# Optimization experiments

Measured on AMD Instinct MI355X. Metric: run time of the kernel, lower is better.

Reference implementation:

```python
import jax, jax.numpy as jnp
from jax import lax
import numpy as np

D_MODEL = 2048
BATCH = 4
SEQ = 4096
DEPTH = 4

CTX_LEN = 256
GRID_W = 64
EPS = 1e-6
F_MIN = 1e-30
N_MOD = 6

HEAD_DIM = 128
ATTN_HEADS = 8
ATTN_KV_HEADS = 2
ATTN_GROUP = ATTN_HEADS // ATTN_KV_HEADS
ATTN_Q_BLOCK = 128
ROPE_THETA = 10000.0
ATTN_Q_W = ATTN_HEADS * HEAD_DIM
ATTN_KV_W = ATTN_KV_HEADS * HEAD_DIM

HG_HEADS = 4
HG_DK = 128
HG_DV = 128
HG_CHUNK = 16
HG_K_W = HG_HEADS * HG_DK
HG_V_W = HG_HEADS * HG_DV

SG_GROUPS = 4
SG_DIM = 128
SG_CHUNK = 128
SG_W = SG_GROUPS * SG_DIM

D_MIX = ATTN_Q_W + HG_V_W + SG_W
IN_SIZES = (ATTN_Q_W, ATTN_KV_W, ATTN_KV_W, HG_K_W, HG_K_W, HG_K_W, HG_V_W, HG_V_W, SG_W, SG_W)
IN_COLS = 5120

D_FF = 5632
CONV_W = 3


def rms_norm(x, g):
    xf = x.astype(jnp.float32)
    y = xf * lax.rsqrt(jnp.mean(xf * xf, axis=-1, keepdims=True) + EPS)
    return (y * g.astype(jnp.float32)).astype(x.dtype)


def axial_rope_tables(n_tokens):
    rows = n_tokens // GRID_W
    row = jnp.repeat(jnp.arange(rows, dtype=jnp.float32), GRID_W)
    col = jnp.tile(jnp.arange(GRID_W, dtype=jnp.float32), rows)
    n_freq = HEAD_DIM // 4
    inv = ROPE_THETA ** (-jnp.arange(n_freq, dtype=jnp.float32) / n_freq)
    ang = jnp.concatenate([row[:, None] * inv, col[:, None] * inv], axis=-1)
    return jnp.cos(ang), jnp.sin(ang)


def apply_rope(x, cos, sin):
    xf = x.astype(jnp.float32).reshape(*x.shape[:-1], HEAD_DIM // 2, 2)
    x1, x2 = xf[..., 0], xf[..., 1]
    cs, sn = cos[None, :, None, :], sin[None, :, None, :]
    out = jnp.stack([x1 * cs - x2 * sn, x1 * sn + x2 * cs], axis=-1)
    return out.reshape(x.shape).astype(x.dtype)


def gqa_softmax(q, k, v):
    s = jnp.einsum('bqkgd,bskd->bkgqs', q, k).astype(jnp.float32) * (HEAD_DIM ** -0.5)
    p = jax.nn.softmax(s, axis=-1).astype(v.dtype)
    return jnp.einsum('bkgqs,bskd->bqkgd', p, v)


def latent_attention(q, k_all, v_all):
    B, T, H, Dh = q.shape
    nb = T // ATTN_Q_BLOCK
    qb = q.reshape(B, nb, ATTN_Q_BLOCK, ATTN_KV_HEADS, ATTN_GROUP, Dh).transpose(1, 0, 2, 3, 4, 5)
    o = lax.map(lambda qblk: gqa_softmax(qblk, k_all, v_all), qb)
    return o.transpose(1, 0, 2, 3, 4, 5).reshape(B, T, H * Dh)


def context_attention(q, k, v):
    B, L, H, Dh = q.shape
    o = gqa_softmax(q.reshape(B, L, ATTN_KV_HEADS, ATTN_GROUP, Dh), k, v)
    return o.reshape(B, L, H * Dh)


def hgrn_lower_bounds(lb_param):
    p = jax.nn.softmax(lb_param.astype(jnp.float32), axis=1)
    return jnp.cumsum(p, axis=1) - p[:, :1]


def hgrn2_gates(f_raw, lb):
    z = f_raw.astype(jnp.float32)
    lb = lb.reshape(HG_HEADS, HG_DK)
    f = lb + (1.0 - lb) * jax.nn.sigmoid(z)
    log_f = jnp.log(jnp.maximum(f, F_MIN))
    k = (1.0 - lb) * jax.nn.sigmoid(-z)
    return log_f, k


def gla_chunkwise(q, k, v, log_f, s0):
    B, T, H, K = q.shape
    V = v.shape[-1]
    C = HG_CHUNK
    N = T // C
    q, k, log_f = [a.reshape(B, N, C, H, K) for a in (q, k, log_f)]
    v = v.reshape(B, N, C, H, V)
    b = jnp.cumsum(log_f, axis=2)
    tri = jnp.tril(jnp.ones((C, C), dtype=bool))[None, None, :, :, None, None]
    diff = b[:, :, :, None] - b[:, :, None, :]
    decay = jnp.where(tri, jnp.exp(jnp.where(tri, diff, 0.0)), 0.0)
    scores = jnp.einsum('bnthk,bnshk,bntshk->bnhts', q, k, decay)
    o_intra = jnp.einsum('bnhts,bnshv->bnthv', scores, v)
    b_last = b[:, :, -1]
    q_dec = q * jnp.exp(b)
    k_dec = k * jnp.exp(b_last[:, :, None] - b)

    def step(S, xs):
        qd, kd, vv, dl = xs
        o = jnp.einsum('bthk,bhkv->bthv', qd, S)
        S = S * dl[..., None] + jnp.einsum('bthk,bthv->bhkv', kd, vv)
        return S, o

    xs = tuple(jnp.moveaxis(a, 1, 0) for a in (q_dec, k_dec, v, jnp.exp(b_last)))
    s_fin, o_inter = lax.scan(step, s0, xs)
    o = o_intra + jnp.moveaxis(o_inter, 0, 1)
    return o.reshape(B, T, H, V), s_fin


def hgrn2_direction(q_l, i_l, f_l, q_c, i_c, f_c, lb):
    B = q_l.shape[0]
    s0 = jnp.zeros((B, HG_HEADS, HG_DK, HG_DV), jnp.float32)
    logf_c, k_c = hgrn2_gates(f_c, lb)
    o_c, s_ctx = gla_chunkwise(q_c, k_c, i_c, logf_c, s0)
    logf_l, k_l = hgrn2_gates(f_l, lb)
    o_l, _ = gla_chunkwise(q_l, k_l, i_l, logf_l, s_ctx)
    return o_l, o_c


def spatial_gating(u, v, norm_g, w_s, b_s):
    B, T, _ = u.shape
    N = T // SG_CHUNK
    u = jax.nn.gelu(u)
    v = rms_norm(jax.nn.gelu(v).reshape(B, T, SG_GROUPS, SG_DIM), norm_g.reshape(SG_GROUPS, SG_DIM))
    v = v.reshape(B, N, SG_CHUNK, SG_GROUPS, SG_DIM)
    mixed = jnp.einsum('gts,bnsgd->bntgd', w_s, v) + b_s.T[:, :, None]
    return u * mixed.reshape(B, T, SG_W)


def conv_ffn(h, w_up, conv_w, conv_b, w_down):
    T = h.shape[1]
    up = h @ w_up
    pad = jnp.pad(up, ((0, 0), (CONV_W // 2, CONV_W // 2), (0, 0)))
    y = conv_b + sum(pad[:, j:j + T] * conv_w[j] for j in range(CONV_W))
    gate, val = jnp.split(y, 2, axis=-1)
    return (jax.nn.silu(gate) * val) @ w_down


def token_mixers(h, hc, w_in, q_g, k_g, lb_f, lb_b, hg_g, sg_g, sg_w, sg_b, cos, sin, need_ctx):
    B, T, _ = h.shape
    L = hc.shape[1]
    splits = np.cumsum(IN_SIZES)[:-1].tolist()
    (aq, ak, av, hq, hff, hfb, hi, hgt, su, sv) = jnp.split(h @ w_in, splits, axis=-1)
    (aqc, akc, avc, hqc, hffc, hfbc, hic, hgtc, suc, svc) = jnp.split(hc @ w_in, splits, axis=-1)

    q = apply_rope(rms_norm(aq.reshape(B, T, ATTN_HEADS, HEAD_DIM), q_g), cos, sin)
    k = apply_rope(rms_norm(ak.reshape(B, T, ATTN_KV_HEADS, HEAD_DIM), k_g), cos, sin)
    v = av.reshape(B, T, ATTN_KV_HEADS, HEAD_DIM)
    kc = rms_norm(akc.reshape(B, L, ATTN_KV_HEADS, HEAD_DIM), k_g)
    vc = avc.reshape(B, L, ATTN_KV_HEADS, HEAD_DIM)
    attn = latent_attention(q, jnp.concatenate([k, kc], axis=1), jnp.concatenate([v, vc], axis=1))

    def heads(a, d):
        return a.astype(jnp.float32).reshape(a.shape[0], a.shape[1], -1, d)
    flip = lambda a: jnp.flip(a, axis=1)
    q_l, i_l = jax.nn.silu(heads(hq, HG_DK)), heads(hi, HG_DV)
    q_c, i_c = jax.nn.silu(heads(hqc, HG_DK)), heads(hic, HG_DV)
    ff_l, fb_l, ff_c, fb_c = heads(hff, HG_DK), heads(hfb, HG_DK), heads(hffc, HG_DK), heads(hfbc, HG_DK)
    o_f, oc_f = hgrn2_direction(q_l, i_l, ff_l, q_c, i_c, ff_c, lb_f)
    o_b, oc_b = hgrn2_direction(flip(q_l), flip(i_l), flip(fb_l), flip(q_c), flip(i_c), flip(fb_c), lb_b)
    hg_out = (rms_norm(o_f + flip(o_b), hg_g).reshape(B, T, HG_V_W)
              * jax.nn.silu(hgt.astype(jnp.float32))).astype(h.dtype)

    sg = spatial_gating(su, sv, sg_g, sg_w, sg_b)

    mix = jnp.concatenate([attn, hg_out, sg], axis=-1)
    if not need_ctx:
        return mix, None
    qc = rms_norm(aqc.reshape(B, L, ATTN_HEADS, HEAD_DIM), q_g)
    attn_c = context_attention(qc, kc, vc)
    hg_c = (rms_norm(oc_f + flip(oc_b), hg_g).reshape(B, L, HG_V_W)
            * jax.nn.silu(hgtc.astype(jnp.float32))).astype(hc.dtype)
    sg_c = spatial_gating(suc, svc, sg_g, sg_w, sg_b)
    mix_c = jnp.concatenate([attn_c, hg_c, sg_c], axis=-1)
    return mix, mix_c


def setup_inputs(seed: int = 0) -> dict:
    key = jax.random.key(seed)
    ks = jax.random.split(key, 24)
    nrm = lambda k, shape, s: jax.random.normal(k, shape, jnp.float32) * s
    L = DEPTH
    return {
        "x": nrm(ks[0], (BATCH, SEQ, D_MODEL), 1.0),
        "c": nrm(ks[1], (BATCH, D_MODEL), 1.0),
        "ctx": nrm(ks[2], (BATCH, CTX_LEN, D_MODEL), 1.0),
        "c_ctx": nrm(ks[3], (D_MODEL,), 1.0),
        "w_ada": nrm(ks[4], (L, D_MODEL, N_MOD * D_MODEL), 0.5 * D_MODEL ** -0.5),
        "b_ada": nrm(ks[5], (L, N_MOD * D_MODEL), 0.02),
        "norm1_g": 1.0 + nrm(ks[6], (L, D_MODEL), 0.02),
        "w_in": nrm(ks[7], (L, D_MODEL, IN_COLS), D_MODEL ** -0.5),
        "q_norm_g": 1.0 + nrm(ks[8], (L, HEAD_DIM), 0.02),
        "k_norm_g": 1.0 + nrm(ks[9], (L, HEAD_DIM), 0.02),
        "hg_lower_bounds": nrm(ks[10], (2, L, HG_K_W), 0.1),
        "hg_norm_g": 1.0 + nrm(ks[11], (L, HG_DV), 0.02),
        "sg_norm_g": 1.0 + nrm(ks[12], (L, SG_W), 0.02),
        "sg_w": nrm(ks[13], (L, SG_GROUPS, SG_CHUNK, SG_CHUNK), SG_CHUNK ** -0.5),
        "sg_b": 1.0 + nrm(ks[14], (L, SG_GROUPS, SG_CHUNK), 0.02),
        "w_out": nrm(ks[15], (L, D_MIX, D_MODEL), D_MIX ** -0.5),
        "norm2_g": 1.0 + nrm(ks[16], (L, D_MODEL), 0.02),
        "w_up": nrm(ks[17], (L, D_MODEL, 2 * D_FF), D_MODEL ** -0.5),
        "conv_w": nrm(ks[18], (L, CONV_W, 2 * D_FF), CONV_W ** -0.5),
        "conv_b": nrm(ks[19], (L, 2 * D_FF), 0.02),
        "w_down": nrm(ks[20], (L, D_FF, D_MODEL), D_FF ** -0.5),
        "final_norm_g": 1.0 + nrm(ks[21], (D_MODEL,), 0.02),
    }


def reference(x, c, ctx, c_ctx, w_ada, b_ada, norm1_g, w_in, q_norm_g, k_norm_g,
              hg_lower_bounds, hg_norm_g, sg_norm_g, sg_w, sg_b, w_out,
              norm2_g, w_up, conv_w, conv_b, w_down, final_norm_g):
    B, T, _ = x.shape
    cos, sin = axial_rope_tables(T)
    lbs = hgrn_lower_bounds(hg_lower_bounds)
    silu_c = jax.nn.silu(c)
    silu_cc = jax.nn.silu(c_ctx)
    cx = ctx
    for l in range(DEPTH):
        need_ctx = l < DEPTH - 1
        mod = (silu_c @ w_ada[l] + b_ada[l]).reshape(B, N_MOD, 1, D_MODEL)
        mod_c = (silu_cc @ w_ada[l] + b_ada[l]).reshape(N_MOD, D_MODEL)

        h = rms_norm(x, norm1_g[l]) * (1.0 + mod[:, 1]) + mod[:, 0]
        hc = rms_norm(cx, norm1_g[l]) * (1.0 + mod_c[1]) + mod_c[0]
        mix, mix_c = token_mixers(h, hc, w_in[l], q_norm_g[l], k_norm_g[l], lbs[0, l], lbs[1, l],
                                  hg_norm_g[l], sg_norm_g[l], sg_w[l], sg_b[l], cos, sin, need_ctx)
        x = x + mod[:, 2] * (mix @ w_out[l])

        h2 = rms_norm(x, norm2_g[l]) * (1.0 + mod[:, 4]) + mod[:, 3]
        x = x + mod[:, 5] * conv_ffn(h2, w_up[l], conv_w[l], conv_b[l], w_down[l])

        if need_ctx:
            cx = cx + mod_c[2] * (mix_c @ w_out[l])
            hc2 = rms_norm(cx, norm2_g[l]) * (1.0 + mod_c[4]) + mod_c[3]
            cx = cx + mod_c[5] * conv_ffn(hc2, w_up[l], conv_w[l], conv_b[l], w_down[l])
    return rms_norm(x, final_norm_g)
```

## Files before the change

kernel.hip:

```cpp
#include <hip/hip_runtime.h>
#include <cstdio>
#include <cstdint>
#ifndef MK_ONE_LAUNCH
#define MK_ONE_LAUNCH 1
#endif
namespace pg8 {
#define PG8_LAS __attribute__((address_space(3)))
typedef unsigned short bf16_t;
typedef short bf16x8 __attribute__((ext_vector_type(8)));
typedef float f32x4 __attribute__((ext_vector_type(4)));
typedef unsigned u32x4 __attribute__((ext_vector_type(4)));
constexpr int BM = 256, BK = 64, HALF = 128, HTB = HALF * BK * 2  , STAGE_BYTES = 8 * HTB, NXCD = 8, WGM = 8;

__host__ __device__ __forceinline__ int lds_byte(int r, int c) { const int st = (r >> 4) * 2 + (c >> 5), rr = r & 15, cc = c & 31, ob = rr * 64 + cc * 2; return st * 1024 + (ob ^ (((ob >> 9) & 1) << 5)); }
__host__ __device__ __forceinline__ void stage_rc(int b, int& R, int& C) { const int st = b / 1024, sb = b % 1024, swz = sb ^ (((sb >> 9) & 1) << 5); R = (st >> 1) * 16 + swz / 64; C = (st & 1) * 32 + (swz % 64) / 2; }
__host__ __device__ __forceinline__ int perm32(int rho) { const int n = rho >> 4, i = rho & 15; return 8 * (i >> 2) + 4 * n + (i & 3); }

struct Unit { int pm, pn; };
struct Gemm { const bf16_t* A; const bf16_t* Bt; int M, N, K; };

struct StaticOrder {
    int nM, nN, nwg, G, c;
    __host__ __device__ void init(int M, int N, int G_, int c_) { nM = M / BM; nN = N / BM; nwg = nM * nN; G = G_; c = c_; }
    __host__ __device__ bool next(int i, Unit& u) const {
// ... 118 lines not shown
            PG8_LDB(B1, 0, 1); PG8_STAGE(PG8_SB(0, 0), b2, voffB);
            PG8_BAR; PG8_WAIT_L(0); PG8_MMA(0, 1, At, B1); PG8_BAR;
            PG8_LDA(At, 0, 1); PG8_STAGE(PG8_SA(0, 0), a2, voffA);
            PG8_BAR; PG8_WAIT_L(0); PG8_MMA(1, 0, At, B0); PG8_BAR; PG8_SCHED;
            PG8_STAGE(PG8_SB(0, 1), b2 + hstep, voffB);
            PG8_WAIT_V(6); PG8_BAR; PG8_MMA(1, 1, At, B1); PG8_BAR;
            PG8_LDB(B0, 1, 0); PG8_SCHED; PG8_LDA(At, 1, 0); PG8_STAGE(PG8_SA(0, 1), a2 + hstep, voffA);
            PG8_WAIT_L(8); PG8_BAR; PG8_WAIT_L(0); PG8_MMA(0, 0, At, B0); PG8_BAR; PG8_SCHED;
            PG8_LDB(B1, 1, 1); PG8_STAGE(PG8_SB(1, 0), b3, voffB);
            PG8_BAR; PG8_WAIT_L(0); PG8_MMA(0, 1, At, B1); PG8_BAR;
            PG8_LDA(At, 1, 1); PG8_STAGE(PG8_SA(1, 0), a3, voffA);
            PG8_BAR; PG8_WAIT_L(0); PG8_MMA(1, 0, At, B0); PG8_BAR; PG8_SCHED;
            PG8_STAGE(PG8_SB(1, 1), b3 + hstep, voffB);
            PG8_WAIT_V(6); PG8_BAR; PG8_MMA(1, 1, At, B1); PG8_BAR;
            }
        }
        if constexpr (ALIGN_EPI) { if (wr == 0) PG8_BAR; }
        if constexpr (!Epi::AFTER_DRAIN) { E(acc, cur, wr, wc, fr, fq); S.done(cur); }
        if (!has_next) break;
#pragma unroll
        for (int a = 0; a < 2; ++a)
#pragma unroll
            for (int b = 0; b < 2; ++b)
#pragma unroll
                for (int m = 0; m < 4; ++m)
#pragma unroll
                    for (int n = 0; n < 2; ++n) acc[a][b][m][n] = (f32x4){0.f, 0.f, 0.f, 0.f};
        cur = nxt; cA = nA; cB = nB; ++ui;
        if constexpr (ALIGN_EPI) { if (wr == 1) PG8_BAR; }
    }
    PG8_WAIT_V(0);
    if constexpr (!ALIGN_EPI) { if (wr == 0) PG8_BAR; }
    PG8_BAR;
    if constexpr (Epi::AFTER_DRAIN) { E.fused(acc, cur, wr, wc, fr, fq, lds, wid, lane); S.done(cur); }
#undef PG8_SA
#undef PG8_SB
#undef PG8_STAGE
#undef PG8_LDA
#undef PG8_LDB
#undef PG8_MMA
#undef PG8_WAIT_V
#undef PG8_WAIT_L
#undef PG8_BAR
#undef PG8_SCHED
}
}
constexpr int DM = 2048, NB = 4, SEQ = 4096, CTXL = 256, DEPTH = 4;
constexpr int TB = SEQ + CTXL;
constexpr int R = NB * TB;
constexpr int INC = 5120, DFF = 5632, UPC = 2 * DFF, NMODC = 6 * DM;
constexpr int C_AQ = 0, C_AK = 1024, C_AV = 1280, C_HQ = 1536, C_HFF = 2048, C_HFB = 2560, C_HI = 3072, C_HGT = 3584, C_SU = 4096, C_SV = 4608;
constexpr float EPS = 1e-6f;
constexpr int NWAVES = 8, NTHR = 512;
constexpr int NPHASE = 3 + 10 * DEPTH;

constexpr size_t MiB = 1u << 20;
constexpr size_t WS_CTL = 0, CTL_ZERO_BYTES = 4 * MiB;
constexpr size_t WS_MOD = 3 * MiB;
constexpr size_t WS_MISC = 1146 * MiB;
constexpr size_t WS_W = 4 * MiB, W_LAYER = 94 * MiB, W_IN = 0, W_OUT = 20 * MiB, W_UP = 28 * MiB, W_DN = 72 * MiB;
constexpr size_t WS_X = 380 * MiB;
constexpr size_t WS_H = 516 * MiB;
constexpr size_t WS_PROJ = 584 * MiB;
constexpr size_t WS_QN = 754 * MiB;
constexpr size_t WS_KN = 788 * MiB;
constexpr size_t WS_MIX = 797 * MiB;
constexpr size_t WS_HS = 865 * MiB;
constexpr size_t WS_HD = 897 * MiB;
constexpr size_t WS_HO = 898 * MiB;
constexpr size_t WS_UP = 584 * MiB;
constexpr size_t WS_ACT = 958 * MiB;
constexpr size_t WS_SWIN = 1 * MiB;
constexpr size_t WS_SWUP = WS_SWIN + 512 * 1024;
constexpr size_t WS_GS = 1145 * MiB;
constexpr size_t WS_END = 1147 * MiB;
constexpr size_t WS_RS = 65536;
static_assert(WS_RS + (size_t)2 * DEPTH * R * 4 <= WS_SWIN && WS_SWIN + (size_t)DEPTH * 5 * INC * 4 <= WS_SWUP && WS_SWUP + (size_t)DEPTH * 5 * UPC * 4 <= WS_MOD && WS_MOD + (size_t)DEPTH * 5 * NMODC * 4 <= CTL_ZERO_BYTES && WS_GS + (size_t)DEPTH * 2 * 5 * DM * 4 <= WS_MISC && WS_MISC + 65536 <= WS_END && WS_MOD + (size_t)DEPTH * 5 * NMODC * 4 <= WS_W, "ws map 4");
static_assert(WS_HO + (size_t)2 * R * 512 * 4 <= 966 * MiB && WS_UP + (size_t)R * UPC * 2 <= WS_ACT && WS_ACT + (size_t)R * DFF * 2 <= WS_GS, "ws map");
static_assert(WS_PROJ + (size_t)R * INC * 2 <= WS_QN && WS_QN + (size_t)R * 1024 * 2 <= WS_KN && WS_KN + (size_t)R * 256 * 2 <= WS_MIX && WS_MIX + (size_t)R * DM * 2 <= WS_HS, "ws map 2");
static_assert(WS_X + (size_t)R * DM * 4 <= WS_H && WS_H + (size_t)R * DM * 2 <= WS_PROJ && WS_W + DEPTH * W_LAYER <= WS_X, "ws map 3");
constexpr int CW_BAR = 4096;
constexpr int CW_Q0 = 64;

constexpr int RING_BYTES = 131072, LDSCTL_OFF = RING_BYTES, MISC_OFF = LDSCTL_OFF + 320, LDS_BYTES = 147456;

#define GAS __attribute__((address_space(1)))
#define LAS __attribute__((address_space(3)))
typedef unsigned short bf16;
typedef float v4f __attribute__((ext_vector_type(4)));
typedef unsigned v4u __attribute__((ext_vector_type(4)));
typedef unsigned v2u __attribute__((ext_vector_type(2)));
typedef float v2f __attribute__((ext_vector_type(2)));
typedef GAS unsigned gu32;
#define AS4 __attribute__((address_space(4)))
typedef const AS4 unsigned char* kptr_t;
#define LDS_WAIT() asm volatile("s_waitcnt lgkmcnt(0)" ::: "memory")
__device__ __forceinline__ float bf2f(unsigned u) { return __uint_as_float(u << 16); }
__device__ __forceinline__ unsigned f2bf(float f) { unsigned u = __float_as_uint(f); return (u + 0x7fffu + ((u >> 16) & 1u)) >> 16; }
__device__ __forceinline__ unsigned pk2(float lo, float hi) { return f2bf(lo) | (f2bf(hi) << 16); }
__device__ __forceinline__ unsigned cvtpk_rne(float lo, float hi) { unsigned r; asm volatile("v_cvt_pk_bf16_f32 %0, %1, %2" : "=v"(r) : "v"(lo), "v"(hi)); return r; }
__device__ __forceinline__ float dpp_f(float v, const int ctrl_unused) { return v; }
#define DPP_ADD(v, ctrl) ((v) + __builtin_bit_cast(float, __builtin_amdgcn_update_dpp(0, __builtin_bit_cast(int, (v)), (ctrl), 0xf, 0xf, false)))
__device__ __forceinline__ float wave_sum(float v) {
    v = DPP_ADD(v, 0xB1);
    v = DPP_ADD(v, 0x4E);
    v = DPP_ADD(v, 0x141);
    v = DPP_ADD(v, 0x140);
// ... 361 lines not shown
        }
    }
}
typedef short hbf16x8 __attribute__((ext_vector_type(8)));
__device__ __forceinline__ v4f mfma_bf(v4u a, v4u b, v4f c) { return __builtin_amdgcn_mfma_f32_16x16x32_bf16(__builtin_bit_cast(hbf16x8, a), __builtin_bit_cast(hbf16x8, b), c, 0, 0, 0); }
__device__ __forceinline__ unsigned cvtpk_hw(float lo, float hi) { unsigned r; asm volatile("v_cvt_pk_bf16_f32 %0, %1, %2" : "=v"(r) : "v"(lo), "v"(hi)); return r; }
constexpr int SG_PB = 272;
__device__ __forceinline__ void sg_unit(int b, int n, int g, int l, const bf16* PROJ, bf16* MIX, const float* sgg, const float* sgw, const float* sgb, LAS unsigned char* Vt, int tid, int lane, int wave) {
    const int row0 = b * TB + n * 128, c4 = lane >> 4, l15 = lane & 15;
    v4u wf[4];
    {   const float* W = sgw + ((size_t)(l * 4 + g) * 128 + 16 * wave + l15) * 128 + 8 * c4;
#pragma unroll
        for (int ks = 0; ks < 4; ++ks) { const v4f a0 = *(const v4f*)(W + 32 * ks), a1 = *(const v4f*)(W + 32 * ks + 4);
            wf[ks].x = cvtpk_hw(a0.x, a0.y); wf[ks].y = cvtpk_hw(a0.z, a0.w); wf[ks].z = cvtpk_hw(a1.x, a1.y); wf[ks].w = cvtpk_hw(a1.z, a1.w); } }
    const size_t orow = (size_t)(row0 + 16 * wave + l15);
    v2u uraw[8];
#pragma unroll
    for (int dt = 0; dt < 8; ++dt) uraw[dt] = *(const v2u*)(PROJ + orow * INC + C_SU + g * 128 + 16 * dt + 4 * c4);
    const float bsv = sgb[(l * 4 + g) * 128 + 16 * wave + l15];
    {
        const int s = tid >> 2, q = tid & 3;
        const v4u* src = (const v4u*)(PROJ + (size_t)(row0 + s) * INC + C_SV + g * 128 + 32 * q);
        float ge[32]; float ss = 0.f;
#pragma unroll
        for (int i = 0; i < 4; ++i) { const v4u w = src[i];
#pragma unroll
            for (int e = 0; e < 4; ++e) { const float a0 = gelu_tanh(bf2f(w[e] & 0xffffu)), a1 = gelu_tanh(bf2f(w[e] >> 16)); ge[8 * i + 2 * e] = a0; ge[8 * i + 2 * e + 1] = a1; ss += a0 * a0 + a1 * a1; } }
        ss += __shfl_xor(ss, 1); ss += __shfl_xor(ss, 2);
        const float rstd = 1.0f / sqrtf(ss * (1.f / 128.f) + EPS);
        const float* gp = sgg + g * 128 + 32 * q;
#pragma unroll
        for (int i = 0; i < 32; ++i) *(LAS bf16*)(Vt + (32 * q + i) * SG_PB + 2 * s) = (bf16)(cvtpk_hw(ge[i] * rstd * gp[i], 0.f) & 0xffffu);
    }
    __syncthreads();
#pragma unroll
    for (int dt = 0; dt < 8; ++dt) {
        v4f acc = (v4f){0.f, 0.f, 0.f, 0.f};
#pragma unroll
        for (int ks = 0; ks < 4; ++ks) acc = mfma_bf(*(const LAS v4u*)(Vt + (16 * dt + l15) * SG_PB + (32 * ks + 8 * c4) * 2), wf[ks], acc);
        const float u0 = gelu_tanh(bf2f(uraw[dt].x & 0xffffu)), u1 = gelu_tanh(bf2f(uraw[dt].x >> 16)), u2 = gelu_tanh(bf2f(uraw[dt].y & 0xffffu)), u3 = gelu_tanh(bf2f(uraw[dt].y >> 16));
        v2u o; o.x = cvtpk_hw(u0 * (acc[0] + bsv), u1 * (acc[1] + bsv)); o.y = cvtpk_hw(u2 * (acc[2] + bsv), u3 * (acc[3] + bsv));
        *(v2u*)(MIX + orow * DM + 1536 + g * 128 + 16 * dt + 4 * c4) = o;
    }
    __syncthreads();
}

__device__ __forceinline__ int hg_row(int b, int dir, int P) {
    if (P < CTXL) return b * TB + SEQ + (dir ? CTXL - 1 - P : P);
    const int t = P - CTXL; return b * TB + (dir ? SEQ - 1 - t : t);
}
constexpr int NCH = 136, SCH = 17, NSC = NCH / SCH;
constexpr size_t WS_QF = 966 * MiB, WS_KF = 1000 * MiB, WS_VF = 1034 * MiB, WS_PF = 1068 * MiB, WS_DF = 1077 * MiB;
static_assert(WS_DF + (size_t)32 * NCH * 512 <= WS_GS, "fragment buffers inside the mixer-half scratch");
constexpr int PL_T = 0, PL_QF = 4096, PL_KF = PL_QF + 8192, PL_VF = PL_KF + 8192, PL_PF = PL_VF + 8192, PL_QP = PL_PF + 2048, PL_KP1 = PL_QP + 8704, PL_KP0 = PL_KP1 + 8704;

__device__ __forceinline__ unsigned bf1(float x) { return cvtpk_hw(x, 0.f) & 0xffffu; }
__device__ __forceinline__ void hgrn_pre(int l, const bf16* PROJ, const float* LBS, unsigned char* QF, unsigned char* KF, unsigned char* VF, unsigned char* PF, float* DF,
                                         LAS unsigned char* L, int bx, int G, int tid, int lane, int wave) {
    const int kp = lane, jj = wave, c4 = lane >> 4, l15 = lane & 15;
    constexpr float LOG2E = 1.4426950408889634f, CLAMP2 = 115.f;
    LAS v2f* T = (LAS v2f*)(L + PL_T);
    unsigned zr[4], qr[4], vr[4];
#define PRE_LOAD(it_) do { const int ch_ = (it_) / NCH, ci_ = (it_) - ch_ * NCH, dir_ = ch_ & 1, bh_ = ch_ >> 1, h_ = bh_ & 3; \
        const bf16* pr_ = PROJ + (size_t)hg_row(bh_ >> 2, dir_, 32 * ci_ + 4 * jj) * INC + h_ * 128 + 2 * kp; const long st_ = dir_ ? -(long)INC : (long)INC; const int cf_ = dir_ ? C_HFB : C_HFF; \
        _Pragma("unroll") for (int i = 0; i < 4; ++i) { zr[i] = *(const unsigned*)(pr_ + cf_); qr[i] = *(const unsigned*)(pr_ + C_HQ); vr[i] = *(const unsigned*)(pr_ + C_HI); pr_ += st_; } } while (0)
    if (bx < 32 * NCH) PRE_LOAD(bx);
#pragma unroll 1
    for (int it = bx; it < 32 * NCH; it += G) {
        const int chain = it / NCH;
        const int dir = chain & 1, h = (chain >> 1) & 3;
        const v2f lb2 = *(const v2f*)(LBS + (dir * DEPTH + l) * 512 + h * 128 + 2 * kp);
        float cs[2][4], kk[2][4], qq[2][4];
#pragma unroll
        for (int i = 0; i < 4; ++i)
#pragma unroll
            for (int e = 0; e < 2; ++e) {
                float z = bf2f(e ? zr[i] >> 16 : zr[i] & 0xffffu); z = fminf(fmaxf(z, -40.f), 40.f);
                const float q = bf2f(e ? qr[i] >> 16 : qr[i] & 0xffffu);
                qq[e][i] = q * __builtin_amdgcn_rcpf(1.f + __builtin_amdgcn_exp2f(-q * LOG2E));
                const float lb = e ? lb2.y : lb2.x, oml = 1.f - lb;
                const float ez = __builtin_amdgcn_exp2f(-z * LOG2E), sg = __builtin_amdgcn_rcpf(1.f + ez);
                cs[e][i] = __builtin_amdgcn_logf(fmaxf(lb + oml * sg, 1e-30f)); kk[e][i] = oml * ez * sg;
            }
        v2u vfa, vfb;
        vfa.x = (vr[0] & 0xffffu) | (vr[1] << 16); vfa.y = (vr[2] & 0xffffu) | (vr[3] << 16);
        vfb.x = (vr[0] >> 16) | (vr[1] & 0xffff0000u); vfb.y = (vr[2] >> 16) | (vr[3] & 0xffff0000u);
        if (it + G < 32 * NCH) PRE_LOAD(it + G);
#pragma unroll
        for (int e = 0; e < 2; ++e)
#pragma unroll
            for (int i = 1; i < 4; ++i) cs[e][i] += cs[e][i - 1];
        T[jj * 64 + kp] = (v2f){cs[0][3], cs[1][3]};
        __syncthreads();
        v2f pre = (v2f){0.f, 0.f}, bend = pre, b15 = pre;
#pragma unroll
        for (int w = 0; w < 8; ++w) { const v2f t = T[w * 64 + kp]; bend += t; if (w < 4) b15 += t; if (w < jj) pre += t; }
        LAS unsigned char* qfp = L + PL_QF + (((jj >> 2) * 4 + (kp >> 4)) * 64 + ((kp >> 1) & 3) * 16 + 4 * (jj & 3)) * 16 + (4 * ((kp >> 3) & 1) + 2 * (kp & 1)) * 2;
        LAS unsigned char* qpp = L + PL_QP + (4 * jj) * 272 + 4 * kp;
        float kh[2][4];
#pragma unroll
        for (int i = 0; i < 4; ++i) {
            float qt[2], qp[2], kp1[2], kp0[2];
#pragma unroll
            for (int e = 0; e < 2; ++e) {
                const float bi = (e ? pre.y : pre.x) + cs[e][i], be = e ? bend.y : bend.x, bm = e ? b15.y : b15.x;
                qt[e] = qq[e][i] * __builtin_amdgcn_exp2f(bi);
                kh[e][i] = kk[e][i] * __builtin_amdgcn_exp2f(be - bi);
                qp[e] = (jj < 4) ? qt[e] : qq[e][i] * __builtin_amdgcn_exp2f(bi - bm);
                kp1[e] = kk[e][i] * __builtin_amdgcn_exp2f(fminf(bm - bi, CLAMP2));
                kp0[e] = (jj < 4) ? kk[e][i] * __builtin_amdgcn_exp2f(fminf(-bi, CLAMP2)) : 0.f;
            }
            *(LAS unsigned*)(qfp + i * 16) = cvtpk_hw(qt[0], qt[1]);
            *(LAS unsigned*)(qpp + i * 272) = cvtpk_hw(qp[0], qp[1]);
            *(LAS unsigned*)(qpp + (PL_KP1 - PL_QP) + i * 272) = cvtpk_hw(kp1[0], kp1[1]);
            if (jj < 4) *(LAS unsigned*)(qpp + (PL_KP0 - PL_QP) + i * 272) = cvtpk_hw(kp0[0], kp0[1]);
        }
        {
            const int ka = 2 * kp, fo = ((ka >> 4) * 64 + (jj >> 1) * 16 + (ka & 15)) * 16 + 8 * (jj & 1);
            v2u w0, w1; w0.x = cvtpk_hw(kh[0][0], kh[0][1]); w0.y = cvtpk_hw(kh[0][2], kh[0][3]); w1.x = cvtpk_hw(kh[1][0], kh[1][1]); w1.y = cvtpk_hw(kh[1][2], kh[1][3]);
            *(LAS v2u*)(L + PL_KF + fo) = w0; *(LAS v2u*)(L + PL_KF + fo + 16) = w1;
            *(LAS v2u*)(L + PL_VF + fo) = vfa; *(LAS v2u*)(L + PL_VF + fo + 16) = vfb; }
        if (jj == 0) *(v2f*)(DF + (size_t)it * 128 + 2 * kp) = (v2f){__builtin_amdgcn_exp2f(bend.x), __builtin_amdgcn_exp2f(bend.y)};
        __syncthreads();
        if (wave < 3) {
            const LAS unsigned char* qa = L + PL_QP + ((wave == 0 ? 0 : 16) + l15) * 272 + c4 * 16;
            const LAS unsigned char* kb = (wave == 0 ? L + PL_KP0 + l15 * 272 : L + PL_KP1 + ((wave == 2 ? 16 : 0) + l15) * 272) + c4 * 16;
            v4f p = (v4f){0.f, 0.f, 0.f, 0.f};
#pragma unroll
            for (int s = 0; s < 4; ++s) p = mfma_bf(*(const LAS v4u*)(qa + s * 64), *(const LAS v4u*)(kb + s * 64), p);
            const int mt = wave == 0 ? 0 : 1, sidx = (wave == 2 ? 16 : 0) + l15;
#pragma unroll
            for (int r = 0; r < 4; ++r) { const int tl = 4 * c4 + r; const float v = (wave == 1 || l15 <= tl) ? p[r] : 0.f;
                *(LAS bf16*)(L + PL_PF + (mt * 64 + (sidx >> 3) * 16 + tl) * 16 + (sidx & 7) * 2) = (bf16)bf1(v); }
        } else if (wave == 3) {
            if (lane < 32) { unsigned zz; asm volatile("v_mov_b32 %0, 0" : "=v"(zz)); *(LAS v4u*)(L + PL_PF + (32 + lane) * 16) = (v4u){zz, zz, zz, zz}; }
        }
        __syncthreads();
        *(v4u*)(QF + (size_t)it * 8192 + tid * 16) = *(const LAS v4u*)(L + PL_QF + tid * 16);
        *(v4u*)(KF + (size_t)it * 8192 + tid * 16) = *(const LAS v4u*)(L + PL_KF + tid * 16);
        *(v4u*)(VF + (size_t)it * 8192 + tid * 16) = *(const LAS v4u*)(L + PL_VF + tid * 16);
        if (tid < 128) *(v4u*)(PF + (size_t)it * 2048 + tid * 16) = *(const LAS v4u*)(L + PL_PF + tid * 16);
    }
#undef PRE_LOAD
    __syncthreads();
}
constexpr int HU_Q = 0, HU_K = 8192, HU_P = 16384, HU_D = 18432, HU_SLOT = 18944;
template <bool WITH_OUT>
__device__ __forceinline__ void hgrn_unit2(int chain, int sc, const unsigned char* QF, const unsigned char* KF, const unsigned char* VF, const unsigned char* PF, const float* DF,
                                           float* HS, float* HD, float* HO, LAS unsigned char* L, int tid, int lane, int wave) {
    const int dir = chain & 1, bh = chain >> 1, b = bh >> 2, h = bh & 3, c4 = lane >> 4, l15 = lane & 15;
    v4f acc[8], dprod[8];
    const size_t item0 = (size_t)chain * NCH + sc * SCH;
    v4u rq, rk, rp, rd;
#define HU_LOAD(it_) do { if (WITH_OUT) rq = *(const v4u*)(QF + (it_) * 8192 + tid * 16); rk = *(const v4u*)(KF + (it_) * 8192 + tid * 16); \
        if (WITH_OUT && tid < 128) rp = *(const v4u*)(PF + (it_) * 2048 + tid * 16); if (tid < 32) rd = *(const v4u*)((const unsigned char*)DF + (it_) * 512 + tid * 16); } while (0)
#define HU_WRITE(s_) do { LAS unsigned char* sl_ = L + (s_) * HU_SLOT; if (WITH_OUT) *(LAS v4u*)(sl_ + HU_Q + tid * 16) = rq; *(LAS v4u*)(sl_ + HU_K + tid * 16) = rk; \
        if (WITH_OUT && tid < 128) *(LAS v4u*)(sl_ + HU_P + tid * 16) = rp; if (tid < 32) *(LAS v4u*)(sl_ + HU_D + tid * 16) = rd; } while (0)
    HU_LOAD(item0);
    v4u vf = ((const v4u*)(VF + item0 * 8192))[wave * 64 + lane];
    if (WITH_OUT && sc > 0) {
        const float* slot = HS + (size_t)(chain * NSC + sc - 1) * 16384;
#pragma unroll
        for (int kt = 0; kt < 8; ++kt)
#pragma unroll
            for (int r = 0; r < 4; ++r) acc[kt][r] = slot[(16 * kt + 4 * c4 + r) * 128 + 16 * wave + l15];
    } else {
#pragma unroll
        for (int kt = 0; kt < 8; ++kt) acc[kt] = (v4f){0.f, 0.f, 0.f, 0.f};
    }
#pragma unroll
    for (int kt = 0; kt < 8; ++kt) dprod[kt] = (v4f){1.f, 1.f, 1.f, 1.f};
    HU_WRITE(0);
    __syncthreads();
#pragma unroll 1
    for (int step = 0; step < SCH; ++step) {
        const LAS unsigned char* sl = L + (step & 1) * HU_SLOT;
        v4u vfn = vf;
        if (step < SCH - 1) { HU_LOAD(item0 + step + 1); vfn = ((const v4u*)(VF + (item0 + step + 1) * 8192))[wave * 64 + lane]; }
        if (WITH_OUT) {
            v4u sb[4];
#pragma unroll
            for (int ks = 0; ks < 4; ++ks) { sb[ks].x = cvtpk_hw(acc[2 * ks][0], acc[2 * ks][1]); sb[ks].y = cvtpk_hw(acc[2 * ks][2], acc[2 * ks][3]);
                sb[ks].z = cvtpk_hw(acc[2 * ks + 1][0], acc[2 * ks + 1][1]); sb[ks].w = cvtpk_hw(acc[2 * ks + 1][2], acc[2 * ks + 1][3]); }
#pragma unroll
            for (int mt = 0; mt < 2; ++mt) {
                v4f o = (v4f){0.f, 0.f, 0.f, 0.f};
#pragma unroll
                for (int ks = 0; ks < 4; ++ks) o = mfma_bf(*(const LAS v4u*)(sl + HU_Q + ((mt * 4 + ks) * 64 + lane) * 16), sb[ks], o);
                o = mfma_bf(*(const LAS v4u*)(sl + HU_P + (mt * 64 + lane) * 16), vf, o);
#pragma unroll
                for (int r = 0; r < 4; ++r) { const int row = hg_row(b, dir, 32 * (sc * SCH + step) + 16 * mt + 4 * c4 + r);
                    HO[((size_t)dir * R + row) * 512 + h * 128 + 16 * wave + l15] = o[r]; }
            }
        }
#pragma unroll
        for (int kt = 0; kt < 8; ++kt) { const v4f d = *(const LAS v4f*)(sl + HU_D + (16 * kt + 4 * c4) * 4);
            acc[kt] = acc[kt] * d; acc[kt] = mfma_bf(*(const LAS v4u*)(sl + HU_K + (kt * 64 + lane) * 16), vf, acc[kt]); if (!WITH_OUT) dprod[kt] = dprod[kt] * d; }
// ... 133 lines not shown

    if (IN(0)) {
        PH_BEGIN
        float* MOD = (float*)(ws + WS_MOD);
        p0_mod(KIN(I_C), KIN(I_CCTX), KIN(I_WADA), KIN(I_BADA), ldsp, MOD, tid, lane, wave, bx, G);
        if (bx == G - 1) {
            float* LBS = (float*)(ws + WS_MISC); float* RCOS = (float*)(ws + WS_MISC + 16384); float* RSIN = (float*)(ws + WS_MISC + 24576);
            const float* lbp = KIN(I_LBP);
            for (int i = tid; i < 1024; i += NTHR) { const int dir = i >> 9, ci = i & 511; float v[DEPTH], mx = -3.0e38f;
#pragma unroll
                for (int l = 0; l < DEPTH; ++l) { v[l] = lbp[(dir * DEPTH + l) * 512 + ci]; mx = fmaxf(mx, v[l]); }
                float s = 0.f;
#pragma unroll
                for (int l = 0; l < DEPTH; ++l) { v[l] = expf(v[l] - mx); s += v[l]; }
                float cum = 0.f;
#pragma unroll
                for (int l = 0; l < DEPTH; ++l) { if (l > 0) cum += v[l] / s; LBS[(dir * DEPTH + l) * 512 + ci] = cum; } }
            for (int i = tid; i < 2048; i += NTHR) { const int pos = i >> 5, fi = i & 31; const float inv = powf(10000.f, -(float)fi / 32.f); const float ang = (float)pos * inv; RCOS[i] = cosf(ang); RSIN[i] = sinf(ang); }
        }
        __syncthreads();
        {
            LAS float* scr = (LAS float*)(ldsp + wave * 16384);
            for (int it = gw; it < convert_count<2 | 8>(); it += NGW) convert_item<2 | 8>(0, it, kp, ws, scr, lane);
        }
        GRID_BAR();
    }

    if (IN(1)) { PH_BEGIN
        const float* MOD = (const float*)(ws + WS_MOD);
        {
            const float* xin = KIN(I_X); const float* cin = KIN(I_CTX); bf16* H = (bf16*)(ws + WS_H); float* RS0 = (float*)(ws + WS_RS); const float* g = KIN(I_N1G);
            for (int m = gw; m < R; m += NGW) {
                const int b = m / TB, t = m - b * TB; const float* mrow = MOD + (size_t)(t >= SEQ ? 4 : b) * NMODC;
                const v4f* xr = (const v4f*)(t < SEQ ? xin + ((size_t)b * SEQ + t) * DM : cin + ((size_t)b * CTXL + (t - SEQ)) * DM) + lane; float ss = 0.f;
#pragma unroll
                for (int j = 0; j < 8; ++j) { const v4f v = xr[64 * j]; ss += (v.x * v.x + v.y * v.y) + (v.z * v.z + v.w * v.w); const int c = 4 * lane + 256 * j;
                    const v4f y = v * *(const v4f*)(g + c) * (1.f + *(const v4f*)(mrow + 1 * DM + c));
                    v2u w; w.x = pk2(y.x, y.y); w.y = pk2(y.z, y.w); *(v2u*)(H + (size_t)m * DM + c) = w; }
                ss = wave_sum(ss); if (lane == 0) RS0[m] = ss;
            } }
        {
            float* GS = (float*)(ws + WS_GS); const float* g1 = KIN(I_N1G); const float* g2 = KIN(I_N2G);
            for (int i = gtid; i < DEPTH * 2 * 5 * DM; i += NT) { const int c = i & (DM - 1), r = (i >> 11) % 5, wl = i / (5 * DM), which = wl & 1, l = wl >> 1;
                GS[i] = (which ? g2 : g1)[l * DM + c] * (1.f + MOD[(size_t)(l * 5 + r) * NMODC + (which ? 4 : 1) * DM + c]); } }
        {
            LAS float* scr = (LAS float*)(ldsp + wave * 16384);
            for (int it = gw; it < convert_count<1 | 4>(); it += NGW) convert_item<1 | 4>(0, it, kp, ws, scr, lane);
        }
        GRID_BAR();
    }

#pragma unroll 1
    for (int l = 0; l < DEPTH; ++l) {
        const int pb = 2 + 10 * l; const bool last = (l == DEPTH - 1);
#define MODL ((const float*)(ws + WS_MOD) + (size_t)l * 5 * NMODC)
#define WB   (ws + WS_W + (size_t)l * W_LAYER)
#define RSL(s_) ((float*)(ws + WS_RS) + (size_t)(s_) * R)
#define GSL(l_, which_) ((const float*)(ws + WS_GS) + (size_t)((l_) * 2 + (which_)) * 5 * DM)
        if (IN(pb + 0)) { PH_BEGIN
            pg8::Gemm g{(const bf16*)(ws + WS_H), (const bf16*)(WB + W_IN), R, INC, DM}; TileOrder S; S.init2(INC, G, bx, false);
            EpiBf16N E{(bf16*)(ws + WS_PROJ), INC, RSL(2 * l), (const float*)(ws + WS_SWIN) + (size_t)l * 5 * INC};
            pg8::gemm_phase<EpiBf16N, TileOrder, true, true>(ldsp, g, S, E);
            GRID_BAR();
        }
        if (IN(pb + 1)) { PH_BEGIN
            const bf16* PROJ = (const bf16*)(ws + WS_PROJ);
            qknorm_phase(PROJ, (bf16*)(ws + WS_QN), (bf16*)(ws + WS_KN), KIN(I_QG) + l * 128, KIN(I_KG) + l * 128, (const float*)(ws + WS_MISC + 16384), (const float*)(ws + WS_MISC + 24576), gw, NGW, lane);
            {   const int nch = last ? 32 : 34, nU = NB * nch * 4;
                for (int u = bx; u < nU; u += G) { const int g = u & 3, bn = u >> 2, b = bn / nch, n = bn - b * nch;
                    sg_unit(b, n, g, l, PROJ, (bf16*)(ws + WS_MIX), KIN(I_SGG) + l * 512, KIN(I_SGW), KIN(I_SGB), ldsp, tid, lane, wave); } }
            hgrn_pre(l, PROJ, (const float*)(ws + WS_MISC), ws + WS_QF, ws + WS_KF, ws + WS_VF, ws + WS_PF, (float*)(ws + WS_DF), ldsp, bx, G, tid, lane, wave);
            GRID_BAR();
        }
        if (IN(pb + 2)) { PH_BEGIN
            for (int u = bx; u < 32 * (NSC - 1); u += G) hgrn_unit2<false>(u / (NSC - 1), u % (NSC - 1), ws + WS_QF, ws + WS_KF, ws + WS_VF, ws + WS_PF, (const float*)(ws + WS_DF), (float*)(ws + WS_HS), (float*)(ws + WS_HD), (float*)(ws + WS_HO), ldsp, tid, lane, wave);
            GRID_BAR();
        }
        if (IN(pb + 3)) { PH_BEGIN
            hgrn_scan((float*)(ws + WS_HS), (const float*)(ws + WS_HD), gtid, NT);
            const int nU = last ? 512 : 544;
            for (int u = bx; u < nU; u += G) {
                int b, hq, row_q, row_k, seq;
                if (u < 512) { const int xcd = u & 7, idx = u >> 3; b = xcd >> 1; hq = (xcd & 1) * 4 + (idx >> 4); row_k = b * TB; row_q = row_k + (idx & 15) * 256; seq = TB; }
                else { const int uc = u - 512; b = uc >> 3; hq = uc & 7; row_k = b * TB + SEQ; row_q = row_k; seq = CTXL; }
                const int kvh = hq >> 2;
                att::attn_dense_body((const bf16*)(ws + WS_QN) + (size_t)row_q * 1024 + hq * 128, (const bf16*)(ws + WS_KN) + (size_t)row_k * 256 + kvh * 128,
                                     (const bf16*)(ws + WS_PROJ) + (size_t)row_k * INC + C_AV + kvh * 128, (bf16*)(ws + WS_MIX) + (size_t)row_q * DM + hq * 128, seq, (char*)lds);
            }
            GRID_BAR();
        }
        if (IN(pb + 4)) { PH_BEGIN
            for (int u = bx; u < 32 * NSC; u += G) hgrn_unit2<true>(u & 31, u >> 5, ws + WS_QF, ws + WS_KF, ws + WS_VF, ws + WS_PF, (const float*)(ws + WS_DF), (float*)(ws + WS_HS), (float*)(ws + WS_HD), (float*)(ws + WS_HO), ldsp, tid, lane, wave);
            GRID_BAR();
        }
        if (IN(pb + 5)) { PH_BEGIN hg_combine((const float*)(ws + WS_HO), (const bf16*)(ws + WS_PROJ), (bf16*)(ws + WS_MIX), KIN(I_HGG) + l * 128, last, gw, NGW, lane); GRID_BAR(); }
        if (IN(pb + 6)) { PH_BEGIN
            pg8::Gemm g{(const bf16*)(ws + WS_MIX), (const bf16*)(WB + W_OUT), R, DM, DM}; TileOrder S; S.init2(DM, G, bx, last);
            EpiResGate<true> E{(float*)(ws + WS_X), MODL, 2, (bf16*)(ws + WS_H), GSL(l, 1), RSL(2 * l + 1), l == 0 ? KIN(I_X) : nullptr, l == 0 ? KIN(I_CTX) : nullptr};
            pg8::gemm_phase<EpiResGate<true>, TileOrder, true, true>(ldsp, g, S, E);
            if (!last) {
                const int nfull = (G == 256) ? 32 : 0; LAS float* scr = (LAS float*)(ldsp + wave * 16384);
                if (bx >= nfull) for (int it = (bx - nfull) * NWAVES + wave; it < convert_count<1 | 2>(); it += (G - nfull) * NWAVES) convert_item<1 | 2>(l + 1, it, kp, ws, scr, lane);
            }
            GRID_BAR();
        }
        if (IN(pb + 7)) { PH_BEGIN
            pg8::Gemm g{(const bf16*)(ws + WS_H), (const bf16*)(WB + W_UP), R, UPC, DM}; TileOrder S; S.init2(UPC, G, bx, last);
            EpiBf16N E{(bf16*)(ws + WS_UP), UPC, RSL(2 * l + 1), (const float*)(ws + WS_SWUP) + (size_t)l * 5 * UPC};
            pg8::gemm_phase<EpiBf16N, TileOrder, true, true>(ldsp, g, S, E);
            GRID_BAR();
        }
        if (IN(pb + 8)) { PH_BEGIN conv_act_phase((const bf16*)(ws + WS_UP), (bf16*)(ws + WS_ACT), KIN(I_CW) + (size_t)l * 3 * UPC, KIN(I_CB) + (size_t)l * UPC, last, gtid, NT); GRID_BAR(); }
        if (IN(pb + 9)) { PH_BEGIN
            pg8::Gemm g{(const bf16*)(ws + WS_ACT), (const bf16*)(WB + W_DN), R, DM, DFF}; TileOrder S; S.init2(DM, G, bx, last);
            if (!last) { EpiResGate<true> E{(float*)(ws + WS_X), MODL, 5, (bf16*)(ws + WS_H), GSL(l + 1, 0), RSL(2 * l + 2), nullptr, nullptr};
                pg8::gemm_phase<EpiResGate<true>, TileOrder, true, true>(ldsp, g, S, E);
                const int nfull = (G == 256) ? 32 : 0; LAS float* scr = (LAS float*)(ldsp + wave * 16384);
                if (bx >= nfull) for (int it = (bx - nfull) * NWAVES + wave; it < convert_count<4 | 8>(); it += (G - nfull) * NWAVES) convert_item<4 | 8>(l + 1, it, kp, ws, scr, lane); }
            else { EpiResGate<false> E{(float*)(ws + WS_X), MODL, 5, nullptr, nullptr, nullptr, nullptr, nullptr};
                pg8::gemm_phase<EpiResGate<false>, TileOrder, true, true>(ldsp, g, S, E); }
            GRID_BAR();
        }
    }
    if (IN(NPHASE - 1)) { PH_BEGIN
        const float* g = KIN(I_FNG); const float* X = (const float*)(ws + WS_X); float* out = KOUT();
        for (int m = gw; m < NB * SEQ; m += NGW) {
            const int b = m >> 12, t = m & 4095;
            const v4f* xr = (const v4f*)(X + (size_t)(b * TB + t) * DM) + lane;
            v4f v[8]; float ss = 0.f;
#pragma unroll
            for (int j = 0; j < 8; ++j) { v[j] = xr[64 * j]; ss += (v[j].x * v[j].x + v[j].y * v[j].y) + (v[j].z * v[j].z + v[j].w * v[j].w); }
            const float rstd = 1.0f / sqrtf(wave_sum(ss) * (1.f / DM) + EPS);
            v4f* orow = (v4f*)(out + (size_t)m * DM) + lane;
#pragma unroll
            for (int j = 0; j < 8; ++j) orow[64 * j] = v[j] * rstd * *(const v4f*)(g + 4 * lane + 256 * j);
        }
    }
#undef IN
}

extern "C" void kernel_launch(void* const* d_in, const int* in_sizes, int n_in, void* d_out, int out_size, void* d_ws, size_t ws_size, hipStream_t stream) {
    static int grid = 0;
    if (grid == 0) {
        if (n_in != 22 || in_sizes[0] != NB * SEQ * DM || out_size != NB * SEQ * DM || ws_size < WS_END) {
            fprintf(stderr, "kernel_launch: unexpected shapes (n_in %d in0 %d out %d ws %zu, need ws >= %zu); nothing launched\n", n_in, n_in > 0 ? in_sizes[0] : -1, out_size, ws_size, (size_t)WS_END); grid = -1; return; }
        int dev = 0, cus = 0, per_cu = 0;
        if (hipGetDevice(&dev) != hipSuccess || hipDeviceGetAttribute(&cus, hipDeviceAttributeMultiprocessorCount, dev) != hipSuccess) { grid = -1; return; }
        if (hipFuncSetAttribute((const void*)mk_fwd, hipFuncAttributeMaxDynamicSharedMemorySize, LDS_BYTES) != hipSuccess) { fprintf(stderr, "kernel_launch: hipFuncSetAttribute failed\n"); grid = -1; return; }
        if (hipOccupancyMaxActiveBlocksPerMultiprocessor(&per_cu, (const void*)mk_fwd, NTHR, LDS_BYTES) != hipSuccess || per_cu < 1)
            fprintf(stderr, "kernel_launch: note: occupancy query reports %d workgroups per CU\n", per_cu);
        (void)hipGetLastError();
        grid = cus;
    }
    if (grid < 0) return;
    if (hipMemsetAsync((char*)d_ws + WS_CTL, 0, CTL_ZERO_BYTES, stream) != hipSuccess) return;
    Args a{};
    for (int i = 0; i < 22; ++i) a.in[i] = (const float*)d_in[i];
    a.out = (float*)d_out; a.ws = (unsigned char*)d_ws;
#if MK_ONE_LAUNCH
    a.ph_lo = 0; a.ph_hi = NPHASE;
    hipLaunchKernelGGL(mk_fwd, dim3(grid), dim3(NTHR), LDS_BYTES, stream, a);
#else
    for (int p = 0; p < NPHASE; ++p) { a.ph_lo = p; a.ph_hi = p + 1; hipLaunchKernelGGL(mk_fwd, dim3(grid), dim3(NTHR), LDS_BYTES, stream, a); }
#endif
    const hipError_t le = hipPeekAtLastError();
    if (le != hipSuccess) fprintf(stderr, "kernel_launch: launch failed: %s\n", hipGetErrorName(le));
// ... 2 lines not shown
```

Before: 9.651 ms.

## Fuse HGRN per-superchunk state accumulation into the preprocessing phase

Measured after the change: 9.582 ms. About the same (-0.7%).

```diff
diff --git a/kernel.hip b/kernel.hip
--- a/kernel.hip
+++ b/kernel.hip
@@ -194,7 +194,7 @@
 constexpr int C_AQ = 0, C_AK = 1024, C_AV = 1280, C_HQ = 1536, C_HFF = 2048, C_HFB = 2560, C_HI = 3072, C_HGT = 3584, C_SU = 4096, C_SV = 4608;
 constexpr float EPS = 1e-6f;
 constexpr int NWAVES = 8, NTHR = 512;
-constexpr int NPHASE = 3 + 10 * DEPTH;
+constexpr int NPHASE = 3 + 9 * DEPTH;
 
 constexpr size_t MiB = 1u << 20;
 constexpr size_t WS_CTL = 0, CTL_ZERO_BYTES = 4 * MiB;
@@ -662,10 +662,10 @@
 constexpr int NCH = 136, SCH = 17, NSC = NCH / SCH;
 constexpr size_t WS_QF = 966 * MiB, WS_KF = 1000 * MiB, WS_VF = 1034 * MiB, WS_PF = 1068 * MiB, WS_DF = 1077 * MiB;
 static_assert(WS_DF + (size_t)32 * NCH * 512 <= WS_GS, "fragment buffers inside the mixer-half scratch");
-constexpr int PL_T = 0, PL_QF = 4096, PL_KF = PL_QF + 8192, PL_VF = PL_KF + 8192, PL_PF = PL_VF + 8192, PL_QP = PL_PF + 2048, PL_KP1 = PL_QP + 8704, PL_KP0 = PL_KP1 + 8704;
+constexpr int PL_DD = 53248  , PL_T = 0, PL_QF = 4096, PL_KF = PL_QF + 8192, PL_VF = PL_KF + 8192, PL_PF = PL_VF + 8192, PL_QP = PL_PF + 2048, PL_KP1 = PL_QP + 8704, PL_KP0 = PL_KP1 + 8704;
 
 __device__ __forceinline__ unsigned bf1(float x) { return cvtpk_hw(x, 0.f) & 0xffffu; }
-__device__ __forceinline__ void hgrn_pre(int l, const bf16* PROJ, const float* LBS, unsigned char* QF, unsigned char* KF, unsigned char* VF, unsigned char* PF, float* DF,
+__device__ __forceinline__ void hgrn_pre(int l, const bf16* PROJ, const float* LBS, unsigned char* QF, unsigned char* KF, unsigned char* VF, unsigned char* PF, float* DF, float* HS, float* HD,
                                          LAS unsigned char* L, int bx, int G, int tid, int lane, int wave) {
     const int kp = lane, jj = wave, c4 = lane >> 4, l15 = lane & 15;
     constexpr float LOG2E = 1.4426950408889634f, CLAMP2 = 115.f;
@@ -674,9 +674,15 @@
 #define PRE_LOAD(it_) do { const int ch_ = (it_) / NCH, ci_ = (it_) - ch_ * NCH, dir_ = ch_ & 1, bh_ = ch_ >> 1, h_ = bh_ & 3; \
         const bf16* pr_ = PROJ + (size_t)hg_row(bh_ >> 2, dir_, 32 * ci_ + 4 * jj) * INC + h_ * 128 + 2 * kp; const long st_ = dir_ ? -(long)INC : (long)INC; const int cf_ = dir_ ? C_HFB : C_HFF; \
         _Pragma("unroll") for (int i = 0; i < 4; ++i) { zr[i] = *(const unsigned*)(pr_ + cf_); qr[i] = *(const unsigned*)(pr_ + C_HQ); vr[i] = *(const unsigned*)(pr_ + C_HI); pr_ += st_; } } while (0)
-    if (bx < 32 * NCH) PRE_LOAD(bx);
 #pragma unroll 1
-    for (int it = bx; it < 32 * NCH; it += G) {
+    for (int s = bx; s < 32 * NSC; s += G) {
+    v4f acc[8], dprod[8];
+#pragma unroll
+    for (int kt = 0; kt < 8; ++kt) { acc[kt] = (v4f){0.f, 0.f, 0.f, 0.f}; dprod[kt] = (v4f){1.f, 1.f, 1.f, 1.f}; }
+    const int it0 = (s >> 3) * NCH + (s & 7) * SCH;
+    PRE_LOAD(it0);
+#pragma unroll 1
+    for (int it = it0; it < it0 + SCH; ++it) {
         const int chain = it / NCH;
         const int dir = chain & 1, h = (chain >> 1) & 3;
         const v2f lb2 = *(const v2f*)(LBS + (dir * DEPTH + l) * 512 + h * 128 + 2 * kp);
@@ -695,7 +701,7 @@
         v2u vfa, vfb;
         vfa.x = (vr[0] & 0xffffu) | (vr[1] << 16); vfa.y = (vr[2] & 0xffffu) | (vr[3] << 16);
         vfb.x = (vr[0] >> 16) | (vr[1] & 0xffff0000u); vfb.y = (vr[2] >> 16) | (vr[3] & 0xffff0000u);
-        if (it + G < 32 * NCH) PRE_LOAD(it + G);
+        if (it + 1 < it0 + SCH) PRE_LOAD(it + 1);
 #pragma unroll
         for (int e = 0; e < 2; ++e)
 #pragma unroll
@@ -730,7 +736,7 @@
             v2u w0, w1; w0.x = cvtpk_hw(kh[0][0], kh[0][1]); w0.y = cvtpk_hw(kh[0][2], kh[0][3]); w1.x = cvtpk_hw(kh[1][0], kh[1][1]); w1.y = cvtpk_hw(kh[1][2], kh[1][3]);
             *(LAS v2u*)(L + PL_KF + fo) = w0; *(LAS v2u*)(L + PL_KF + fo + 16) = w1;
             *(LAS v2u*)(L + PL_VF + fo) = vfa; *(LAS v2u*)(L + PL_VF + fo + 16) = vfb; }
-        if (jj == 0) *(v2f*)(DF + (size_t)it * 128 + 2 * kp) = (v2f){__builtin_amdgcn_exp2f(bend.x), __builtin_amdgcn_exp2f(bend.y)};
+        if (jj == 0) { const v2f dd = (v2f){__builtin_amdgcn_exp2f(bend.x), __builtin_amdgcn_exp2f(bend.y)}; *(v2f*)(DF + (size_t)it * 128 + 2 * kp) = dd; *(LAS v2f*)(L + PL_DD + 8 * kp) = dd; }
         __syncthreads();
         if (wave < 3) {
             const LAS unsigned char* qa = L + PL_QP + ((wave == 0 ? 0 : 16) + l15) * 272 + c4 * 16;
@@ -746,13 +752,31 @@
             if (lane < 32) { unsigned zz; asm volatile("v_mov_b32 %0, 0" : "=v"(zz)); *(LAS v4u*)(L + PL_PF + (32 + lane) * 16) = (v4u){zz, zz, zz, zz}; }
         }
         __syncthreads();
+        if ((s & 7) < NSC - 1) {
+            const v4u vfr = *(const LAS v4u*)(L + PL_VF + (wave * 64 + lane) * 16);
+#pragma unroll
+            for (int kt = 0; kt < 8; ++kt) { const v4f d = *(const LAS v4f*)(L + PL_DD + (16 * kt + 4 * c4) * 4);
+                acc[kt] = acc[kt] * d; acc[kt] = mfma_bf(*(const LAS v4u*)(L + PL_KF + (kt * 64 + lane) * 16), vfr, acc[kt]); dprod[kt] = dprod[kt] * d; }
+        }
         *(v4u*)(QF + (size_t)it * 8192 + tid * 16) = *(const LAS v4u*)(L + PL_QF + tid * 16);
         *(v4u*)(KF + (size_t)it * 8192 + tid * 16) = *(const LAS v4u*)(L + PL_KF + tid * 16);
         *(v4u*)(VF + (size_t)it * 8192 + tid * 16) = *(const LAS v4u*)(L + PL_VF + tid * 16);
         if (tid < 128) *(v4u*)(PF + (size_t)it * 2048 + tid * 16) = *(const LAS v4u*)(L + PL_PF + tid * 16);
     }
+    if ((s & 7) < NSC - 1) {
+        float* slot = HS + (size_t)s * 16384;
+#pragma unroll
+        for (int kt = 0; kt < 8; ++kt)
+#pragma unroll
+            for (int r = 0; r < 4; ++r) slot[(16 * kt + 4 * c4 + r) * 128 + 16 * wave + l15] = acc[kt][r];
+        if (wave == 0 && l15 == 0) {
+#pragma unroll
+            for (int kt = 0; kt < 8; ++kt) *(v4f*)(HD + (size_t)s * 128 + 16 * kt + 4 * c4) = dprod[kt];
+        }
+    }
+    __syncthreads();
+    }
 #undef PRE_LOAD
-    __syncthreads();
 }
 constexpr int HU_Q = 0, HU_K = 8192, HU_P = 16384, HU_D = 18432, HU_SLOT = 18944;
 template <bool WITH_OUT>
@@ -992,7 +1016,7 @@
 
 #pragma unroll 1
     for (int l = 0; l < DEPTH; ++l) {
-        const int pb = 2 + 10 * l; const bool last = (l == DEPTH - 1);
+        const int pb = 2 + 9 * l; const bool last = (l == DEPTH - 1);
 #define MODL ((const float*)(ws + WS_MOD) + (size_t)l * 5 * NMODC)
 #define WB   (ws + WS_W + (size_t)l * W_LAYER)
 #define RSL(s_) ((float*)(ws + WS_RS) + (size_t)(s_) * R)
@@ -1009,14 +1033,10 @@
             {   const int nch = last ? 32 : 34, nU = NB * nch * 4;
                 for (int u = bx; u < nU; u += G) { const int g = u & 3, bn = u >> 2, b = bn / nch, n = bn - b * nch;
                     sg_unit(b, n, g, l, PROJ, (bf16*)(ws + WS_MIX), KIN(I_SGG) + l * 512, KIN(I_SGW), KIN(I_SGB), ldsp, tid, lane, wave); } }
-            hgrn_pre(l, PROJ, (const float*)(ws + WS_MISC), ws + WS_QF, ws + WS_KF, ws + WS_VF, ws + WS_PF, (float*)(ws + WS_DF), ldsp, bx, G, tid, lane, wave);
+            hgrn_pre(l, PROJ, (const float*)(ws + WS_MISC), ws + WS_QF, ws + WS_KF, ws + WS_VF, ws + WS_PF, (float*)(ws + WS_DF), (float*)(ws + WS_HS), (float*)(ws + WS_HD), ldsp, bx, G, tid, lane, wave);
             GRID_BAR();
         }
         if (IN(pb + 2)) { PH_BEGIN
-            for (int u = bx; u < 32 * (NSC - 1); u += G) hgrn_unit2<false>(u / (NSC - 1), u % (NSC - 1), ws + WS_QF, ws + WS_KF, ws + WS_VF, ws + WS_PF, (const float*)(ws + WS_DF), (float*)(ws + WS_HS), (float*)(ws + WS_HD), (float*)(ws + WS_HO), ldsp, tid, lane, wave);
-            GRID_BAR();
-        }
-        if (IN(pb + 3)) { PH_BEGIN
             hgrn_scan((float*)(ws + WS_HS), (const float*)(ws + WS_HD), gtid, NT);
             const int nU = last ? 512 : 544;
             for (int u = bx; u < nU; u += G) {
@@ -1029,12 +1049,12 @@
             }
             GRID_BAR();
         }
-        if (IN(pb + 4)) { PH_BEGIN
+        if (IN(pb + 3)) { PH_BEGIN
             for (int u = bx; u < 32 * NSC; u += G) hgrn_unit2<true>(u & 31, u >> 5, ws + WS_QF, ws + WS_KF, ws + WS_VF, ws + WS_PF, (const float*)(ws + WS_DF), (float*)(ws + WS_HS), (float*)(ws + WS_HD), (float*)(ws + WS_HO), ldsp, tid, lane, wave);
             GRID_BAR();
         }
-        if (IN(pb + 5)) { PH_BEGIN hg_combine((const float*)(ws + WS_HO), (const bf16*)(ws + WS_PROJ), (bf16*)(ws + WS_MIX), KIN(I_HGG) + l * 128, last, gw, NGW, lane); GRID_BAR(); }
-        if (IN(pb + 6)) { PH_BEGIN
+        if (IN(pb + 4)) { PH_BEGIN hg_combine((const float*)(ws + WS_HO), (const bf16*)(ws + WS_PROJ), (bf16*)(ws + WS_MIX), KIN(I_HGG) + l * 128, last, gw, NGW, lane); GRID_BAR(); }
+        if (IN(pb + 5)) { PH_BEGIN
             pg8::Gemm g{(const bf16*)(ws + WS_MIX), (const bf16*)(WB + W_OUT), R, DM, DM}; TileOrder S; S.init2(DM, G, bx, last);
             EpiResGate<true> E{(float*)(ws + WS_X), MODL, 2, (bf16*)(ws + WS_H), GSL(l, 1), RSL(2 * l + 1), l == 0 ? KIN(I_X) : nullptr, l == 0 ? KIN(I_CTX) : nullptr};
             pg8::gemm_phase<EpiResGate<true>, TileOrder, true, true>(ldsp, g, S, E);
@@ -1044,14 +1064,14 @@
             }
             GRID_BAR();
         }
-        if (IN(pb + 7)) { PH_BEGIN
+        if (IN(pb + 6)) { PH_BEGIN
             pg8::Gemm g{(const bf16*)(ws + WS_H), (const bf16*)(WB + W_UP), R, UPC, DM}; TileOrder S; S.init2(UPC, G, bx, last);
             EpiBf16N E{(bf16*)(ws + WS_UP), UPC, RSL(2 * l + 1), (const float*)(ws + WS_SWUP) + (size_t)l * 5 * UPC};
             pg8::gemm_phase<EpiBf16N, TileOrder, true, true>(ldsp, g, S, E);
             GRID_BAR();
         }
-        if (IN(pb + 8)) { PH_BEGIN conv_act_phase((const bf16*)(ws + WS_UP), (bf16*)(ws + WS_ACT), KIN(I_CW) + (size_t)l * 3 * UPC, KIN(I_CB) + (size_t)l * UPC, last, gtid, NT); GRID_BAR(); }
-        if (IN(pb + 9)) { PH_BEGIN
+        if (IN(pb + 7)) { PH_BEGIN conv_act_phase((const bf16*)(ws + WS_UP), (bf16*)(ws + WS_ACT), KIN(I_CW) + (size_t)l * 3 * UPC, KIN(I_CB) + (size_t)l * UPC, last, gtid, NT); GRID_BAR(); }
+        if (IN(pb + 8)) { PH_BEGIN
             pg8::Gemm g{(const bf16*)(ws + WS_ACT), (const bf16*)(WB + W_DN), R, DM, DFF}; TileOrder S; S.init2(DM, G, bx, last);
             if (!last) { EpiResGate<true> E{(float*)(ws + WS_X), MODL, 5, (bf16*)(ws + WS_H), GSL(l + 1, 0), RSL(2 * l + 2), nullptr, nullptr};
                 pg8::gemm_phase<EpiResGate<true>, TileOrder, true, true>(ldsp, g, S, E);
```
